# Performance work log

Hardware: AMD Instinct MI355X
Metric: run time of the kernel (lower is better)

Reference implementation:

```python
import math
import jax
import jax.numpy as jnp
from jax import lax

D_MODEL = 1024
BATCH = 2
SEQ = 8192
DEPTH = 4
DEC_BATCH = 1
DEC_SEQ = 16384

N_AB_LAYERS = (DEPTH + 1) // 2
N_CD_LAYERS = DEPTH // 2
D_FF = 4 * D_MODEL
MIX_WIDTH = 3 * D_MODEL // 2
NORM_EPS = 1e-5

RWKV_HEAD = 64
RWKV_WIDTH = D_MODEL // 2
RWKV_HEADS = RWKV_WIDTH // RWKV_HEAD
DECAY_LORA = 64
ICLR_LORA = 64
GATE_LORA = 128
RWKV_GN_EPS = 64e-5
A_IN = 3 * RWKV_WIDTH + 2 * DECAY_LORA + 2 * ICLR_LORA + GATE_LORA

SSM_HEAD = 64
SSM_WIDTH = D_MODEL
SSM_HEADS = SSM_WIDTH // SSM_HEAD
SSM_GROUPS = 2
SSM_STATE = 128
SSM_CONV = 4
SSM_CHUNK = 128
SSM_CONV_DIM = SSM_WIDTH + 2 * SSM_GROUPS * SSM_STATE
B_IN = SSM_WIDTH + SSM_CONV_DIM + 2 * SSM_HEADS
AB_IN = A_IN + B_IN

HG_HEADS = 8
HG_KDIM = 128
HG_VDIM = 64
HG_FDIM = HG_HEADS * HG_KDIM
HG_WIDTH = HG_HEADS * HG_VDIM
HG_CHUNK = 16
C_IN = 3 * HG_FDIM + 2 * HG_WIDTH

RET_HEADS = 4
RET_KDIM = 128
RET_VDIM = 256
RET_QK = RET_HEADS * RET_KDIM
RET_WIDTH = RET_HEADS * RET_VDIM
RET_CHUNK = 128
ROPE_BASE = 10000.0
D_IN = 2 * RET_QK + 2 * RET_WIDTH
CD_IN = C_IN + D_IN


def rms_norm(x, g, eps=NORM_EPS):
    xf = x.astype(jnp.float32)
    y = xf * lax.rsqrt(jnp.mean(xf * xf, axis=-1, keepdims=True) + eps)
    return (y * g.astype(jnp.float32)).astype(x.dtype)


def head_rms_norm(x, w, eps):
    xf = x.astype(jnp.float32)
    y = xf * lax.rsqrt(jnp.mean(xf * xf, axis=-1, keepdims=True) + eps)
    y = y.reshape(*x.shape[:-2], -1)
    return (y * w.astype(jnp.float32)).astype(x.dtype)


def head_group_norm(x, w, b, eps):
    xf = x.astype(jnp.float32)
    xc = xf - jnp.mean(xf, axis=-1, keepdims=True)
    y = xc * lax.rsqrt(jnp.mean(xc * xc, axis=-1, keepdims=True) + eps)
    y = y.reshape(*x.shape[:-2], -1)
    return (y * w.astype(jnp.float32) + b.astype(jnp.float32)).astype(x.dtype)


def l2_normalize(x, eps=1e-12):
    xf = x.astype(jnp.float32)
    n = jnp.sqrt(jnp.sum(xf * xf, axis=-1, keepdims=True))
    return (xf / jnp.maximum(n, eps)).astype(x.dtype)


def split_heads(t, n_heads, head_dim):
    return t.reshape(*t.shape[:-1], n_heads, head_dim)


def both_dirs(fwd, bwd):
    return jnp.concatenate([fwd, jnp.flip(bwd, axis=1)], axis=0)


def split_dirs(t):
    return both_dirs(t[:, :, 0], t[:, :, 1])


def merge_dirs(y):
    n = y.shape[0] // 2
    return y[:n] + jnp.flip(y[n:], axis=1)


def shift_prev(x):
    return jnp.pad(x, ((0, 0), (1, 0), (0, 0)))[:, :-1]


def shift_next(x):
    return jnp.pad(x, ((0, 0), (0, 1), (0, 0)))[:, 1:]


def centred_depthwise_conv(x, w, b):
    width = w.shape[0]
    left = width // 2
    T = x.shape[1]
    xp = jnp.pad(x, ((0, 0), (left, width - 1 - left), (0, 0)))
    y = b
    for j in range(width):
        y = y + xp[:, j:j + T] * w[j]
    return y


def rotary(x):
    T, half = x.shape[1], x.shape[-1] // 2
    inv_freq = ROPE_BASE ** (-jnp.arange(half, dtype=jnp.float32) / half)
    ang = jnp.arange(T, dtype=jnp.float32)[:, None] * inv_freq[None, :]
    cos = jnp.cos(ang)[:, None, :]
    sin = jnp.sin(ang)[:, None, :]
    xf = x.astype(jnp.float32)
    x1, x2 = xf[..., :half], xf[..., half:]
    return jnp.concatenate([x1 * cos - x2 * sin, x2 * cos + x1 * sin], axis=-1).astype(x.dtype)


def hgrn_lower_bounds(lb_param):
    p = jax.nn.softmax(lb_param.astype(jnp.float32), axis=1)
    return jnp.cumsum(p, axis=1) - p[:, :1]


def rwkv7_scan(r, w, k, v, kk, a):
    n, _, h, dh = r.shape

    def step(S, inp):
        r_t, w_t, k_t, v_t, kk_t, a_t = (t.astype(jnp.float32) for t in inp)
        sa = jnp.einsum("nhij,nhj->nhi", S, -kk_t)
        S = (S * w_t[:, :, None, :] + sa[:, :, :, None] * (kk_t * a_t)[:, :, None, :]
             + v_t[:, :, :, None] * k_t[:, :, None, :])
        return S, jnp.einsum("nhij,nhj->nhi", S, r_t)

    xs = tuple(jnp.moveaxis(t, 1, 0) for t in (r, w, k, v, kk, a))
    _, o = lax.scan(step, jnp.zeros((n, h, dh, dh), jnp.float32), xs)
    return jnp.moveaxis(o, 0, 1)


def ssd_chunk_scan(x, da, bm, cm):
    n, T, H, P = x.shape
    G, S = bm.shape[2], bm.shape[3]
    E, L = H // G, SSM_CHUNK
    nc = T // L
    x = x.reshape(n, nc, L, G, E, P)
    bm = bm.reshape(n, nc, L, G, S)
    cm = cm.reshape(n, nc, L, G, S)
    a_cs = jnp.cumsum(da.astype(jnp.float32).reshape(n, nc, L, G, E).transpose(0, 1, 3, 4, 2), axis=-1)
    causal = jnp.tril(jnp.ones((L, L), dtype=bool))
    seg = jnp.where(causal, a_cs[..., :, None] - a_cs[..., None, :], -jnp.inf)
    cb = jnp.einsum("nclgs,ncmgs->ncglm", cm, bm)
    y_diag = jnp.einsum("ncgelm,ncmgep->nclgep", cb[:, :, :, None] * jnp.exp(seg), x)
    states = jnp.einsum("nclgs,ncgel,nclgep->ncgeps", bm, jnp.exp(a_cs[..., -1:] - a_cs), x)
    chunk_decay = jnp.exp(a_cs[..., -1])

    def step(h, inp):
        st, dec = inp
        return h * dec[..., None, None] + st.astype(jnp.float32), h

    _, h_prev = lax.scan(step, jnp.zeros((n, G, E, P, S), jnp.float32),
                         (jnp.moveaxis(states, 1, 0), jnp.moveaxis(chunk_decay, 1, 0)))
    y_off = jnp.einsum("nclgs,ncgeps,ncgel->nclgep", cm, jnp.moveaxis(h_prev, 0, 1), jnp.exp(a_cs))
    return (y_diag + y_off).reshape(n, T, H, P)


def gla_chunk_scan(q, k, v, log_f):
    n, T, H, K = q.shape
    V, L = v.shape[-1], HG_CHUNK
    nc = T // L
    q = q.astype(jnp.float32).reshape(n, nc, L, H, K)
    k = k.astype(jnp.float32).reshape(n, nc, L, H, K)
    v = v.reshape(n, nc, L, H, V)
    b = jnp.cumsum(log_f.astype(jnp.float32).reshape(n, nc, L, H, K), axis=2)
    b_ref = b[:, :, L // 2:L // 2 + 1]
    causal = jnp.tril(jnp.ones((L, L), dtype=bool))
    attn = jnp.einsum("nclhk,ncmhk->nchlm", q * jnp.exp(b - b_ref), k * jnp.exp(b_ref - b))
    o_intra = jnp.einsum("nchlm,ncmhv->nclhv", jnp.where(causal, attn, 0.0), v)

    def step(S, inp):
        qc, kc, vc, dec = inp
        o = jnp.einsum("nlhk,nhkv->nlhv", qc, S)
        S = S * dec[..., None] + jnp.einsum("nlhk,nlhv->nhkv", kc, vc.astype(jnp.float32))
        return S, o

    xs = (jnp.moveaxis(q * jnp.exp(b), 1, 0),
          jnp.moveaxis(k * jnp.exp(b[:, :, -1:] - b), 1, 0),
          jnp.moveaxis(v, 1, 0),
          jnp.moveaxis(jnp.exp(b[:, :, -1]), 1, 0))
    _, o_inter = lax.scan(step, jnp.zeros((n, H, K, V), jnp.float32), xs)
    return (o_intra + jnp.moveaxis(o_inter, 0, 1)).reshape(n, T, H, V)


def retention_chunk_scan(q, k, v, log_gamma):
    n, T, H, K = q.shape
    V, L = v.shape[-1], RET_CHUNK
    nc = T // L
    q = q.astype(jnp.float32).reshape(n, nc, L, H, K)
    k = k.astype(jnp.float32).reshape(n, nc, L, H, K)
    v = v.reshape(n, nc, L, H, V)
    pos = jnp.arange(L, dtype=jnp.float32)
    rel = pos[:, None] - pos[None, :]
    intra_decay = jnp.exp(jnp.where(rel >= 0, rel * log_gamma[:, :, None, None], -jnp.inf))
    scores = jnp.einsum("nclhk,ncmhk->nchlm", q, k) * intra_decay[:, None]
    o_intra = jnp.einsum("nchlm,ncmhv->nclhv", scores, v)
    q_dec = q * jnp.exp((pos[:, None] + 1.0) * log_gamma[:, None, :])[:, None, :, :, None]
    k_dec = k * jnp.exp((L - 1.0 - pos)[:, None] * log_gamma[:, None, :])[:, None, :, :, None]
    chunk_decay = jnp.exp(L * log_gamma)

    def step(S, inp):
        qc, kc, vc = inp
        o = jnp.einsum("nlhk,nhkv->nlhv", qc, S)
        S = S * chunk_decay[:, :, None, None] + jnp.einsum("nlhk,nlhv->nhkv", kc, vc.astype(jnp.float32))
        return S, o

    xs = (jnp.moveaxis(q_dec, 1, 0), jnp.moveaxis(k_dec, 1, 0), jnp.moveaxis(v, 1, 0))
    _, o_inter = lax.scan(step, jnp.zeros((n, H, K, V), jnp.float32), xs)
    return (o_intra + jnp.moveaxis(o_inter, 0, 1)).reshape(n, T, H, V)


def rwkv7_mixer(u, mu, w0, w2, a0, a2, g2, k_k, k_a, r_k, gn_w, gn_b):
    bsz, T, _ = u.shape
    W = RWKV_WIDTH
    u = u + mu[0] * (shift_prev(u) - u) + mu[1] * (shift_next(u) - u)
    o1 = 3 * W
    o2 = o1 + 2 * DECAY_LORA
    o3 = o2 + 2 * ICLR_LORA
    r, k, v = u[..., :W], u[..., W:2 * W], u[..., 2 * W:o1]
    w_lo = u[..., o1:o2].reshape(bsz, T, 2, DECAY_LORA)
    a_lo = u[..., o2:o3].reshape(bsz, T, 2, ICLR_LORA)
    g = jax.nn.sigmoid(u[..., o3:]) @ g2
    w_raw = (w0 + jnp.einsum("btdr,drc->btdc", jnp.tanh(w_lo), w2)).astype(jnp.float32)
    decay = jnp.exp(-jnp.exp(-jax.nn.softplus(-w_raw) - 0.5))
    a = jax.nn.sigmoid(a0 + jnp.einsum("btdr,drc->btdc", a_lo, a2))
    kk = l2_normalize(split_heads(k * k_k, RWKV_HEADS, RWKV_HEAD))
    k_dir = k[:, :, None, :] * (1.0 + (a - 1.0) * k_a)
    rh = split_heads(r, RWKV_HEADS, RWKV_HEAD)
    vh = split_heads(v, RWKV_HEADS, RWKV_HEAD)
    o = rwkv7_scan(both_dirs(rh, rh),
                   split_dirs(split_heads(decay, RWKV_HEADS, RWKV_HEAD)),
                   split_dirs(split_heads(k_dir, RWKV_HEADS, RWKV_HEAD)),
                   both_dirs(vh, vh), both_dirs(kk, kk),
                   split_dirs(split_heads(a, RWKV_HEADS, RWKV_HEAD)))
    o = head_group_norm(merge_dirs(o), gn_w, gn_b, RWKV_GN_EPS)
    bonus = jnp.sum(rh * split_heads(k, RWKV_HEADS, RWKV_HEAD) * split_heads(r_k, RWKV_HEADS, RWKV_HEAD),
                    axis=-1, keepdims=True) * vh
    return ((o + bonus.reshape(bsz, T, W).astype(o.dtype)) * g).astype(u.dtype)


# ... rest of the reference not shown
```

## Files before the change

kernel.hip:

```cpp
#include <hip/hip_runtime.h>
#include <hip/hip_cooperative_groups.h>
#include <cstdio>
#include <cstdint>
namespace cg = cooperative_groups;

#define LAS __attribute__((address_space(3)))
typedef _Float16 h16;
typedef _Float16 h16x8 __attribute__((ext_vector_type(8)));
typedef _Float16 h16x4 __attribute__((ext_vector_type(4)));
typedef float f32x4 __attribute__((ext_vector_type(4)));

constexpr int D = 1024, FF = 4096, MIXW = 1536, MG = 16384;
constexpr int A_IN = 1920, B_IN = 2592, AB_IN = 4512, C_IN = 4096, D_IN = 3072, CD_IN = 7168;
constexpr int LDA_ = 2048, LDB_ = 2816, LDC_ = 4096, LDD_ = 3072;
constexpr int CH_R = 128, CH_M = 256, CH_H = 128, CH_T = 256;
constexpr int SUB = 8;
constexpr int NWAVES = 8, NTHR = 512;
constexpr int LDS_BYTES = 147456;
constexpr size_t MiB = 1u << 20;
constexpr size_t WS_ROT = 0, WS_DEC = 8 * MiB, WS_W = 10 * MiB, WS_HN = 43 * MiB, WS_MIX = 75 * MiB, WS_U = 123 * MiB, WS_ST = 251 * MiB, WS_O = 315 * MiB, WS_BAR = 347 * MiB, WS_END = 348 * MiB;
constexpr size_t W_IN1 = WS_W, W_IN2 = WS_W + 8 * MiB, W_OUT = WS_W + 14 * MiB, W_F1 = WS_W + 17 * MiB, W_F2 = WS_W + 25 * MiB;

struct Args { const float* in[32]; float* out; unsigned char* ws; };
enum { I_XP = 0, I_XS, I_LNMIX, I_LNFFN, I_LNFINAL, I_WOUT, I_W1, I_W2, I_ABW, I_MU, I_W0, I_RW2, I_A0, I_A2, I_G2, I_KK, I_KA, I_RK, I_GNW, I_GNB,
// ... 109 lines not shown
            const char* a2 = last ? nA : cA + (size_t)(t + 2) * kstep; const char* b2 = last ? nB : cB + (size_t)(t + 2) * kstep;
            const char* a3 = a2 + kstep; const char* b3 = b2 + kstep;
            PG8_LDB(B0, 0, 0); PG8_LDB(B1, 0, 1); PG8_SCHED; PG8_LDA(At, 0, 0); PG8_STAGE(PG8_SA(1, 1), a1 + hstep, voffA);
            PG8_WAIT_V(8); PG8_WAIT_L(0); PG8_BAR; PG8_MMA(0, 0, At, B0); PG8_MMA(0, 1, At, B1); PG8_BAR; PG8_SCHED;
            PG8_LDA(At, 0, 1); PG8_STAGE(PG8_SB(0, 0), b2, voffB); PG8_STAGE(PG8_SB(0, 1), b2 + hstep, voffB); PG8_STAGE(PG8_SA(0, 0), a2, voffA);
            PG8_WAIT_V(8); PG8_WAIT_L(0); PG8_BAR; PG8_MMA(1, 0, At, B0); PG8_MMA(1, 1, At, B1); PG8_BAR; PG8_SCHED;
            PG8_LDB(B0, 1, 0); PG8_LDB(B1, 1, 1); PG8_SCHED; PG8_LDA(At, 1, 0); PG8_STAGE(PG8_SA(0, 1), a2 + hstep, voffA);
            PG8_WAIT_V(8); PG8_WAIT_L(0); PG8_BAR; PG8_MMA(0, 0, At, B0); PG8_MMA(0, 1, At, B1); PG8_BAR; PG8_SCHED;
            PG8_LDA(At, 1, 1); PG8_STAGE(PG8_SB(1, 0), b3, voffB); PG8_STAGE(PG8_SB(1, 1), b3 + hstep, voffB); PG8_STAGE(PG8_SA(1, 0), a3, voffA);
            PG8_WAIT_V(8); PG8_WAIT_L(0); PG8_BAR; PG8_MMA(1, 0, At, B0); PG8_MMA(1, 1, At, B1); PG8_BAR; PG8_SCHED;
        }
        if (wr == 0) PG8_BAR;
        E(acc, cur, wr, wc, fr, fq);
        if (!has_next) break;
#pragma unroll
        for (int a = 0; a < 2; ++a)
#pragma unroll
            for (int b = 0; b < 2; ++b)
#pragma unroll
                for (int m = 0; m < 4; ++m)
#pragma unroll
                    for (int n = 0; n < 2; ++n) acc[a][b][m][n] = (f32x4){0.f, 0.f, 0.f, 0.f};
        cur = nxt; cA = nA; cB = nB; ++ui;
        if (wr == 1) PG8_BAR;
    }
    PG8_WAIT_V(0);
    PG8_BAR;
#undef PG8_SA
#undef PG8_SB
#undef PG8_STAGE
#undef PG8_LDA
#undef PG8_LDB
#undef PG8_MMA
#undef PG8_WAIT_V
#undef PG8_WAIT_L
#undef PG8_BAR
#undef PG8_SCHED
}
}


#define XB_TMO      128
#define XB_XCNT(j)  (256  + 64 * (j))
#define XB_XSUB(j)  (1280 + 64 * (j))
#define XB_XGEN(j)  (2304 + 64 * (j))
#define XB_TOP      3328
#define XB_TOPGEN   3392
#define XCD_BAR_WORDS 3456
#define XB_SPIN_CAP (1u << 22)
__device__ __forceinline__ unsigned xb_ld(unsigned* p)              { return __hip_atomic_load(p, __ATOMIC_RELAXED, __HIP_MEMORY_SCOPE_AGENT); }
__device__ __forceinline__ unsigned xb_add(unsigned* p, unsigned v) { return __hip_atomic_fetch_add(p, v, __ATOMIC_RELAXED, __HIP_MEMORY_SCOPE_AGENT); }
__device__ __forceinline__ unsigned xb_xcc_id() { return (unsigned)__builtin_amdgcn_s_getreg((3 << 11) | 20) & 0xFu; }
#define XB_SPIN(cond, bar) do { unsigned _sp = 0; while (cond) { __builtin_amdgcn_s_sleep(1); \
    if ((++_sp & 255u) == 0u) { if (xb_ld(&(bar)[XB_TMO])) break; if (_sp > XB_SPIN_CAP) { atomicAdd(&(bar)[XB_TMO], 1u); break; } } } } while (0)
struct XcdBarrier { unsigned* bar; unsigned x; volatile LAS unsigned* st; };
__device__ __forceinline__ XcdBarrier xcd_barrier_post(unsigned* bar, volatile LAS unsigned* st) {
    XcdBarrier b; b.bar = bar; b.x = xb_xcc_id(); b.st = st;
    if (threadIdx.x == 0) (void)xb_add(&bar[XB_XCNT(b.x)], 1u);
    return b;
}
__device__ __forceinline__ void xcd_barrier_complete(unsigned* bar, unsigned x, unsigned& nloc, unsigned& nx) {
    const unsigned G = gridDim.x * gridDim.y * gridDim.z;
    unsigned sum, cnt, mine, sp = 0u;
    for (;;) {
        sum = 0u; cnt = 0u; mine = 0u;
#pragma unroll
        for (unsigned j = 0; j < 16; ++j) { const unsigned c = xb_ld(&bar[XB_XCNT(j)]); sum += c; cnt += (c > 0u) ? 1u : 0u; mine = (j == x) ? c : mine; }
        if (sum == G) break;
        __builtin_amdgcn_s_sleep(1);
        if ((++sp & 255u) == 0u) { if (xb_ld(&bar[XB_TMO])) break; if (sp > XB_SPIN_CAP) { atomicAdd(&bar[XB_TMO], 1u); break; } }
    }
    nloc = mine > 0u ? mine : 1u; nx = cnt > 0u ? cnt : 1u;
}
__device__ __forceinline__ void xcd_barrier(const XcdBarrier& b) {
    asm volatile("s_waitcnt vmcnt(0)" ::: "memory");
    __syncthreads();
    if (threadIdx.x == 0) {
        unsigned* bar = b.bar;
        __builtin_amdgcn_s_waitcnt(0);
        unsigned nloc = b.st[0], nx = b.st[1];
        if (nloc == 0u) { xcd_barrier_complete(bar, b.x, nloc, nx); b.st[0] = nloc; b.st[1] = nx; }
        const unsigned old = xb_add(&bar[XB_XSUB(b.x)], 1u);
        const unsigned gen = old / nloc;
        if (old + 1u == (gen + 1u) * nloc) {
            __builtin_amdgcn_fence(__ATOMIC_RELEASE, "agent");
            asm volatile("s_waitcnt vmcnt(0)" ::: "memory");
            const unsigned og = xb_add(&bar[XB_TOP], 1u);
            const unsigned tg = og / nx;
            if (og + 1u == (tg + 1u) * nx) xb_add(&bar[XB_TOPGEN], 1u);
            else XB_SPIN(xb_ld(&bar[XB_TOPGEN]) == tg, bar);
            __builtin_amdgcn_fence(__ATOMIC_ACQUIRE, "agent");
            xb_add(&bar[XB_XGEN(b.x)], 1u);
            asm volatile("s_waitcnt vmcnt(0)" ::: "memory");
        } else {
            XB_SPIN(xb_ld(&bar[XB_XGEN(b.x)]) == gen, bar);
            __builtin_amdgcn_fence(__ATOMIC_ACQUIRE, "agent");
            asm volatile("s_waitcnt vmcnt(0)" ::: "memory");
        }
    }
    __syncthreads();
}

struct Ctx {
    const float* in[32]; LAS unsigned char* lds; int tid, lane, wave, gw, ngw, gtid, ngt;
    int layer, j, grp, nseq, T;
    const float* hsrc; float* hdst;
    unsigned char* ws;
};
#define IN(k) (C.in[k])

__device__ __forceinline__ void transpose_item(const float* W, int ldw, int c0, int nvalid, int K, int Npad, h16* WT, LAS float* scr, int item, int lane) {
    const int nblk = Npad / 32, kb = item / nblk, nb = item % nblk, k0 = 64 * kb, n0 = 32 * nb;
    const int n = n0 + (lane & 31);
#pragma unroll 8
    for (int i = 0; i < 32; ++i) { const int kk = 2 * i + (lane >> 5); scr[kk * 33 + (lane & 31)] = (n < nvalid) ? W[(size_t)(k0 + kk) * ldw + c0 + n] : 0.f; }
    WAVE_SYNC();
    const int c = lane & 7;
#pragma unroll
    for (int jj = 0; jj < 4; ++jj) { const int nn = (lane >> 3) + 8 * jj; const LAS float* s = scr + (8 * c) * 33 + nn;
        h16x8 o;
#pragma unroll
        for (int e = 0; e < 8; ++e) o[e] = (h16)s[e * 33];
        *(h16x8*)(WT + (size_t)(n0 + nn) * K + k0 + 8 * c) = o; }
    WAVE_SYNC();
}
__device__ __forceinline__ void phase_weights(Ctx& C) {
    LAS float* scr = (LAS float*)(C.lds + C.wave * 12288);
    const int layer = C.layer, j = C.j;
    const bool ab = (layer & 1) == 0;
    const float* Win = ab ? IN(I_ABW) + (size_t)j * D * AB_IN : IN(I_CDW) + (size_t)j * D * CD_IN;
    const int ldw = ab ? AB_IN : CD_IN;
    const int n1 = ab ? A_IN : C_IN, n1p = ab ? LDA_ : LDC_, n2 = ab ? B_IN : D_IN, n2p = ab ? LDB_ : LDD_;
    const int it1 = (D / 64) * (n1p / 32), it2 = (D / 64) * (n2p / 32), it3 = (MIXW / 64) * (D / 32), it4 = (D / 64) * (FF / 32), it5 = (FF / 64) * (D / 32);
    const int total = it1 + it2 + it3 + it4 + it5;
    for (int it = C.gw; it < total; it += C.ngw) {
        int r = it;
        if (r < it1) { transpose_item(Win, ldw, 0, n1, D, n1p, (h16*)(C.ws + W_IN1), scr, r, C.lane); continue; } r -= it1;
        if (r < it2) { transpose_item(Win, ldw, n1, n2, D, n2p, (h16*)(C.ws + W_IN2), scr, r, C.lane); continue; } r -= it2;
        if (r < it3) { transpose_item(IN(I_WOUT) + (size_t)layer * MIXW * D, D, 0, D, MIXW, D, (h16*)(C.ws + W_OUT), scr, r, C.lane); continue; } r -= it3;
        if (r < it4) { transpose_item(IN(I_W1) + (size_t)layer * D * FF, FF, 0, FF, D, FF, (h16*)(C.ws + W_F1), scr, r, C.lane); continue; } r -= it4;
        transpose_item(IN(I_W2) + (size_t)layer * FF * D, D, 0, D, FF, D, (h16*)(C.ws + W_F2), scr, r, C.lane);
    }
    if (layer == 0) {
        float* rot = (float*)(C.ws + WS_ROT);
        for (int idx = C.gtid; idx < 16384 * 64; idx += C.ngt) { const int t = idx >> 6, i = idx & 63;
            const float invf = exp2f(-(float)i * (13.287712379549449f / 64.f)); const float ang = (float)t * invf;
            rot[t * 128 + i] = cosf(ang); rot[t * 128 + 64 + i] = sinf(ang); }
    }
}
__device__ __forceinline__ void phase_norm(Ctx& C, const float* src, const float* gain, h16* dst) {
    const f32x4 g0 = ((const f32x4*)gain)[C.lane], g1 = ((const f32x4*)gain)[64 + C.lane], g2 = ((const f32x4*)gain)[128 + C.lane], g3 = ((const f32x4*)gain)[192 + C.lane];
    for (int m = C.gw; m < MG; m += C.ngw) {
        const f32x4* xr = (const f32x4*)(src + (size_t)m * D) + C.lane;
        f32x4 v[4]; float s = 0.f;
#pragma unroll
        for (int q = 0; q < 4; ++q) { v[q] = xr[64 * q]; s += (v[q].x * v[q].x + v[q].y * v[q].y) + (v[q].z * v[q].z + v[q].w * v[q].w); }
        const float rstd = rsqrtf(wave_sum(s) * (1.f / D) + 1e-5f);
        v[0] = v[0] * g0 * rstd; v[1] = v[1] * g1 * rstd; v[2] = v[2] * g2 * rstd; v[3] = v[3] * g3 * rstd;
        h16x4* o = (h16x4*)(dst + (size_t)m * D) + C.lane;
#pragma unroll
        for (int q = 0; q < 4; ++q) { h16x4 w; w[0] = (h16)v[q].x; w[1] = (h16)v[q].y; w[2] = (h16)v[q].z; w[3] = (h16)v[q].w; o[64 * q] = w; }
    }
}
__device__ __forceinline__ void phase_final_norm(Ctx& C, float* io, const float* gain) {
    const f32x4 g0 = ((const f32x4*)gain)[C.lane], g1 = ((const f32x4*)gain)[64 + C.lane], g2 = ((const f32x4*)gain)[128 + C.lane], g3 = ((const f32x4*)gain)[192 + C.lane];
    for (int m = C.gw; m < 2 * MG; m += C.ngw) {
        f32x4* xr = (f32x4*)(io + (size_t)m * D) + C.lane;
        f32x4 v[4]; float s = 0.f;
#pragma unroll
        for (int q = 0; q < 4; ++q) { v[q] = xr[64 * q]; s += (v[q].x * v[q].x + v[q].y * v[q].y) + (v[q].z * v[q].z + v[q].w * v[q].w); }
        const float rstd = rsqrtf(wave_sum(s) * (1.f / D) + 1e-5f);
        xr[0] = v[0] * g0 * rstd; xr[64] = v[1] * g1 * rstd; xr[128] = v[2] * g2 * rstd; xr[192] = v[3] * g3 * rstd;
    }
}

template <int KS, int MODE, int NT>
__device__ __forceinline__ void rwkv_lora(Ctx& C, int col0, const float* Wl, const float* bias, h16* outp, int ldo, int noff) {
    const int lane = C.lane, fr = lane & 15, fq = lane >> 4, w = C.wave, T = C.T;
    const h16* U = (const h16*)(C.ws + WS_U);
    const float* mu0p = IN(I_MU) + (size_t)C.j * 2 * A_IN, *mu1p = mu0p + A_IN;
    h16x8 bf[NT][KS];
#pragma unroll
    for (int nt = 0; nt < NT; ++nt)
#pragma unroll
        for (int ks = 0; ks < KS; ++ks)
#pragma unroll
            for (int e = 0; e < 8; ++e) bf[nt][ks][e] = (h16)Wl[(size_t)(ks * 32 + fq * 8 + e) * 512 + w * 64 + noff + nt * 16 + fr];
    float bv[NT];
#pragma unroll
    for (int nt = 0; nt < NT; ++nt) bv[nt] = bias ? bias[w * 64 + noff + nt * 16 + fr] : 0.f;
    for (int tile = blockIdx.x; tile < MG / 16; tile += gridDim.x) {
        f32x4 acc[NT];
#pragma unroll
        for (int nt = 0; nt < NT; ++nt) acc[nt] = (f32x4){0.f, 0.f, 0.f, 0.f};
        const int tok = tile * 16 + fr, t = tok % T;
#pragma unroll
        for (int ks = 0; ks < KS; ++ks) {
            const int c = col0 + ks * 32 + fq * 8;
            const h16* up = U + (size_t)tok * LDA_ + c;
            const h16x8 cur = *(const h16x8*)up;
            h16x8 prv, nxt;
#pragma unroll
            for (int e = 0; e < 8; ++e) { prv[e] = (h16)0.f; nxt[e] = (h16)0.f; }
            if (t > 0) prv = *(const h16x8*)(up - LDA_);
            if (t < T - 1) nxt = *(const h16x8*)(up + LDA_);
            h16x8 af;
#pragma unroll
            for (int e = 0; e < 8; ++e) { const float x = (float)cur[e]; float y = x + mu0p[c + e] * ((float)prv[e] - x) + mu1p[c + e] * ((float)nxt[e] - x);
                if (MODE == 0) y = tanhf(y); else if (MODE == 2) y = sigm(y);
                af[e] = (h16)y; }
#pragma unroll
            for (int nt = 0; nt < NT; ++nt) acc[nt] = __builtin_amdgcn_mfma_f32_16x16x32_f16(af, bf[nt][ks], acc[nt], 0, 0, 0);
        }
#pragma unroll
        for (int nt = 0; nt < NT; ++nt)
#pragma unroll
            for (int e = 0; e < 4; ++e) { const int otok = tile * 16 + fq * 4 + e, n = w * 64 + noff + nt * 16 + fr; float y = acc[nt][e] + bv[nt];
                if (MODE == 0) y = sigm(y) * 0.6065306597126334f; else if (MODE == 1) y = sigm(y);
                outp[(size_t)otok * ldo + n] = (h16)y; }
    }
}
__device__ __forceinline__ void rwkv_pre(Ctx& C) {
    h16* U2 = (h16*)(C.ws + WS_U + 64 * MiB); h16* G = (h16*)(C.ws + WS_MIX) + 512;
    const int j = C.j;
    for (int d = 0; d < 2; ++d) {
        rwkv_lora<2, 0, 4>(C, 1536 + 64 * d, IN(I_RW2) + (size_t)(j * 2 + d) * 64 * 512, IN(I_W0) + (size_t)(j * 2 + d) * 512, U2 + d * 1024, 2048, 0);
        rwkv_lora<2, 1, 4>(C, 1664 + 64 * d, IN(I_A2) + (size_t)(j * 2 + d) * 64 * 512, IN(I_A0) + (size_t)(j * 2 + d) * 512, U2 + d * 1024 + 512, 2048, 0);
    }
    for (int hf = 0; hf < 2; ++hf) rwkv_lora<4, 2, 2>(C, 1792, IN(I_G2) + (size_t)j * 128 * 512, nullptr, G, MIXW, hf * 32);
}
template <int PASS>
__device__ __forceinline__ void rwkv_scan(Ctx& C) {
    const int lane = C.lane, T = C.T, NC = T / CH_R, j = C.j;
    const int nunits = C.nseq * 2 * NC * 8;
    const h16* U = (const h16*)(C.ws + WS_U); const h16* U2 = (const h16*)(C.ws + WS_U + 64 * MiB);
    LAS float* wl = (LAS float*)(C.lds + C.wave * 12288);
    const float* mu0p = IN(I_MU) + (size_t)j * 2 * A_IN, *mu1p = mu0p + A_IN;
    for (int unit = C.gw; unit < nunits; unit += C.ngw) {
        const int hd = unit & 7; int r = unit >> 3; const int c = r % NC; r /= NC; const int dir = r & 1, b = r >> 1;
        const int col = hd * 64 + lane;
        const float m0r = mu0p[col], m1r = mu1p[col], m0k = mu0p[512 + col], m1k = mu1p[512 + col], m0v = mu0p[1024 + col], m1v = mu1p[1024 + col];
        const float kkw = IN(I_KK)[j * 512 + col], kaw = IN(I_KA)[j * 512 + col];
        float* slot = (float*)(C.ws + WS_ST) + (size_t)((((b * 2 + dir) * NC + c) * 8) + hd) * 8192;
        float S[64], P[64];
        if (PASS == 1) {
            int ln = lane; asm volatile("" : "+v"(ln));
#pragma unroll
            for (int q = 0; q < 64; ++q) { S[q] = 0.f; P[q] = (q == ln) ? 1.f : 0.f; }
        } else {
#pragma unroll
            for (int q = 0; q < 16; ++q) { const f32x4 v = *(const f32x4*)(slot + lane * 64 + q * 4); S[4 * q] = v.x; S[4 * q + 1] = v.y; S[4 * q + 2] = v.z; S[4 * q + 3] = v.w; }
        }
        h16* outp = (dir == 0) ? (h16*)(C.ws + WS_MIX) : (h16*)(C.ws + WS_O);
        const int ldo = (dir == 0) ? MIXW : 512;
#pragma unroll 1
        for (int sub = 0; sub < CH_R / SUB; ++sub) {
#pragma unroll 1
            for (int s = 0; s < SUB; ++s) {
                const int p = c * CH_R + sub * SUB + s, t = dir ? T - 1 - p : p; const size_t tok = (size_t)b * T + t;
                const h16* ur = U + tok * LDA_ + col;
                const float rc = (float)ur[0], kc = (float)ur[512], vc = (float)ur[1024];
                float rp = 0.f, kp = 0.f, vp = 0.f, rn = 0.f, kn = 0.f, vn = 0.f;
                if (t > 0) { rp = (float)ur[-LDA_]; kp = (float)ur[512 - LDA_]; vp = (float)ur[1024 - LDA_]; }
                if (t < T - 1) { rn = (float)ur[LDA_]; kn = (float)ur[512 + LDA_]; vn = (float)ur[1024 + LDA_]; }
                const float rr = rc + m0r * (rp - rc) + m1r * (rn - rc), kk_ = kc + m0k * (kp - kc) + m1k * (kn - kc), vv = vc + m0v * (vp - vc) + m1v * (vn - vc);
                const float e = (float)U2[tok * 2048 + dir * 1024 + col], av = (float)U2[tok * 2048 + dir * 1024 + 512 + col];
                const float wdec = __expf(-e);
                const float kx = kk_ * kkw; const float n2 = wave_sum(kx * kx); const float kkn = kx / fmaxf(sqrtf(n2), 1e-12f);
                LAS float* q = wl + s * 384;
                q[lane] = wdec; q[64 + lane] = kkn; q[128 + lane] = kkn * av; q[192 + lane] = kk_ * (1.f + (av - 1.f) * kaw); q[256 + lane] = rr; q[320 + lane] = vv;
            }
            WAVE_SYNC();
#pragma unroll 1
            for (int s = 0; s < SUB; ++s) {
                const LAS f32x4* q = (const LAS f32x4*)(wl + s * 384);
                const float vv = wl[s * 384 + 320 + lane];
                float sa0 = 0.f, sa1 = 0.f, sp0 = 0.f, sp1 = 0.f;
#pragma unroll
                for (int k4 = 0; k4 < 16; ++k4) { const f32x4 kk4 = q[16 + k4];
                    sa0 += S[4 * k4] * kk4.x + S[4 * k4 + 2] * kk4.z; sa1 += S[4 * k4 + 1] * kk4.y + S[4 * k4 + 3] * kk4.w;
                    if (PASS == 1) { sp0 += P[4 * k4] * kk4.x + P[4 * k4 + 2] * kk4.z; sp1 += P[4 * k4 + 1] * kk4.y + P[4 * k4 + 3] * kk4.w; }
                    if ((k4 & 3) == 3) __builtin_amdgcn_sched_barrier(0); }
                const float sa = -(sa0 + sa1), sp = -(sp0 + sp1);
                float o0 = 0.f, o1 = 0.f;
#pragma unroll
                for (int k4 = 0; k4 < 16; ++k4) { const f32x4 w4 = q[k4], b4 = q[32 + k4], d4 = q[48 + k4];
                    S[4 * k4] = S[4 * k4] * w4.x + sa * b4.x + vv * d4.x; S[4 * k4 + 1] = S[4 * k4 + 1] * w4.y + sa * b4.y + vv * d4.y;
                    S[4 * k4 + 2] = S[4 * k4 + 2] * w4.z + sa * b4.z + vv * d4.z; S[4 * k4 + 3] = S[4 * k4 + 3] * w4.w + sa * b4.w + vv * d4.w;
                    if (PASS == 1) { P[4 * k4] = P[4 * k4] * w4.x + sp * b4.x; P[4 * k4 + 1] = P[4 * k4 + 1] * w4.y + sp * b4.y; P[4 * k4 + 2] = P[4 * k4 + 2] * w4.z + sp * b4.z; P[4 * k4 + 3] = P[4 * k4 + 3] * w4.w + sp * b4.w; }
                    else { const f32x4 r4 = q[64 + k4]; o0 += S[4 * k4] * r4.x + S[4 * k4 + 2] * r4.z; o1 += S[4 * k4 + 1] * r4.y + S[4 * k4 + 3] * r4.w; }
                    if ((k4 & 1) == 1) __builtin_amdgcn_sched_barrier(0); }
                if (PASS == 2) { const int p = c * CH_R + sub * SUB + s, t = dir ? T - 1 - p : p; outp[((size_t)b * T + t) * ldo + col] = (h16)(o0 + o1); }
            }
            WAVE_SYNC();
        }
        if (PASS == 1) {
#pragma unroll
            for (int q = 0; q < 16; ++q) { *(f32x4*)(slot + lane * 64 + q * 4) = (f32x4){S[4 * q], S[4 * q + 1], S[4 * q + 2], S[4 * q + 3]};
                *(f32x4*)(slot + 4096 + lane * 64 + q * 4) = (f32x4){P[4 * q], P[4 * q + 1], P[4 * q + 2], P[4 * q + 3]}; }
        }
    }
}
__device__ __forceinline__ void rwkv_cross(Ctx& C) {
    const int T = C.T, NC = T / CH_R, nchains = C.nseq * 16, tid = C.tid;
    LAS float* Cs = (LAS float*)C.lds; LAS float* Ps = Cs + 64 * 65;
    const int i = tid >> 3, jg = tid & 7;
    for (int chain = blockIdx.x; chain < nchains; chain += gridDim.x) {
        const int hd = chain & 7, dir = (chain >> 3) & 1, b = chain >> 4;
        float cr[8];
#pragma unroll
        for (int k = 0; k < 8; ++k) cr[k] = 0.f;
        for (int c = 0; c < NC; ++c) {
            float* base = (float*)(C.ws + WS_ST) + (size_t)((((b * 2 + dir) * NC + c) * 8) + hd) * 8192;
            const f32x4 s0 = *(const f32x4*)(base + i * 64 + jg * 8), s1 = *(const f32x4*)(base + i * 64 + jg * 8 + 4);
            const f32x4 p0 = *(const f32x4*)(base + 4096 + tid * 8), p1 = *(const f32x4*)(base + 4096 + tid * 8 + 4);
            *(LAS f32x4*)(Ps + tid * 8) = p0; *(LAS f32x4*)(Ps + tid * 8 + 4) = p1;
#pragma unroll
            for (int k = 0; k < 8; ++k) Cs[i * 65 + jg * 8 + k] = cr[k];
            *(f32x4*)(base + i * 64 + jg * 8) = (f32x4){cr[0], cr[1], cr[2], cr[3]}; *(f32x4*)(base + i * 64 + jg * 8 + 4) = (f32x4){cr[4], cr[5], cr[6], cr[7]};
            __syncthreads();
            float nr[8] = {s0.x, s0.y, s0.z, s0.w, s1.x, s1.y, s1.z, s1.w};
#pragma unroll 8
            for (int m = 0; m < 64; ++m) { const float cm = Cs[i * 65 + m]; const f32x4 a0 = *(const LAS f32x4*)(Ps + m * 64 + jg * 8), a1 = *(const LAS f32x4*)(Ps + m * 64 + jg * 8 + 4);
                nr[0] += cm * a0.x; nr[1] += cm * a0.y; nr[2] += cm * a0.z; nr[3] += cm * a0.w; nr[4] += cm * a1.x; nr[5] += cm * a1.y; nr[6] += cm * a1.z; nr[7] += cm * a1.w; }
            __syncthreads();
#pragma unroll
            for (int k = 0; k < 8; ++k) cr[k] = nr[k];
        }
    }
}
__device__ __forceinline__ void rwkv_final(Ctx& C) {
    const int lane = C.lane, T = C.T, j = C.j, c0 = lane * 8;
    const h16* U = (const h16*)(C.ws + WS_U); h16* MIX = (h16*)(C.ws + WS_MIX); const h16* O = (const h16*)(C.ws + WS_O);
    const float* mu0p = IN(I_MU) + (size_t)j * 2 * A_IN, *mu1p = mu0p + A_IN;
    for (int tok = C.gw; tok < MG; tok += C.ngw) {
        const int t = tok % T;
        const h16x8 of = *(const h16x8*)(MIX + (size_t)tok * MIXW + c0), ob = *(const h16x8*)(O + (size_t)tok * 512 + c0), gg = *(const h16x8*)(MIX + (size_t)tok * MIXW + 512 + c0);
        float o[8], s = 0.f;
#pragma unroll
        for (int e = 0; e < 8; ++e) { o[e] = (float)of[e] + (float)ob[e]; s += o[e]; }
        s += __shfl_xor(s, 1); s += __shfl_xor(s, 2); s += __shfl_xor(s, 4);
        const float mean = s * (1.f / 64.f); float v2 = 0.f;
#pragma unroll
        for (int e = 0; e < 8; ++e) { o[e] -= mean; v2 += o[e] * o[e]; }
        v2 += __shfl_xor(v2, 1); v2 += __shfl_xor(v2, 2); v2 += __shfl_xor(v2, 4);
        const float rstd = rsqrtf(v2 * (1.f / 64.f) + 64e-5f);
        float rv[3][8];
#pragma unroll
        for (int part = 0; part < 3; ++part) {
            const h16* up = U + (size_t)tok * LDA_ + part * 512 + c0;
            const h16x8 cur = *(const h16x8*)up; h16x8 prv, nxt;
#pragma unroll
            for (int e = 0; e < 8; ++e) { prv[e] = (h16)0.f; nxt[e] = (h16)0.f; }
            if (t > 0) prv = *(const h16x8*)(up - LDA_);
            if (t < T - 1) nxt = *(const h16x8*)(up + LDA_);
#pragma unroll
            for (int e = 0; e < 8; ++e) { const float x = (float)cur[e]; rv[part][e] = x + mu0p[part * 512 + c0 + e] * ((float)prv[e] - x) + mu1p[part * 512 + c0 + e] * ((float)nxt[e] - x); }
        }
        float rk = 0.f;
#pragma unroll
        for (int e = 0; e < 8; ++e) rk += rv[0][e] * rv[1][e] * IN(I_RK)[j * 512 + c0 + e];
        rk += __shfl_xor(rk, 1); rk += __shfl_xor(rk, 2); rk += __shfl_xor(rk, 4);
        h16x8 w;
#pragma unroll
        for (int e = 0; e < 8; ++e) { const float y = o[e] * rstd * IN(I_GNW)[j * 512 + c0 + e] + IN(I_GNB)[j * 512 + c0 + e]; w[e] = (h16)((y + rk * rv[2][e]) * (float)gg[e]); }
        *(h16x8*)(MIX + (size_t)tok * MIXW + c0) = w;
    }
}

enum { MX_MAMBA = 0, MX_HGRN = 1, MX_RET = 2 };
template <int MX> struct MXC;
template <> struct MXC<MX_MAMBA> { static constexpr int CH = CH_M, NH = 16, LDU = LDB_; };
template <> struct MXC<MX_HGRN>  { static constexpr int CH = CH_H, NH = 8,  LDU = LDC_; };
template <> struct MXC<MX_RET>   { static constexpr int CH = CH_T, NH = 16, LDU = LDD_; };

__device__ __forceinline__ float ret_gamma(Ctx& C, int dir, int head) { return __expf(-__expf(IN(I_RETLD)[(C.j * 2 + dir) * 4 + head])); }

__device__ __forceinline__ void mamba_pre(Ctx& C) {
    const int T = C.T, j = C.j;
    const h16* U = (const h16*)(C.ws + WS_U); h16* BC = (h16*)(C.ws + WS_U + 88 * MiB); float* DT = (float*)(C.ws + WS_U + 104 * MiB); h16* XS = (h16*)(C.ws + WS_ST + 32 * MiB);
    const float* cw = IN(I_CONVW) + (size_t)j * 4 * 1536; const float* cb = IN(I_CONVB) + (size_t)j * 1536;
    for (int idx = C.gtid; idx < MG * 192; idx += C.ngt) {
        const int tok = idx / 192, q = idx - tok * 192, t = tok % T, c = q * 8;
        float acc[8];
#pragma unroll
        for (int e = 0; e < 8; ++e) acc[e] = cb[c + e];
#pragma unroll
        for (int jj = 0; jj < 4; ++jj) { const int tt = t + jj - 2;
            if (tt >= 0 && tt < T) { const h16x8 x = *(const h16x8*)(U + (size_t)(tok + jj - 2) * LDB_ + 1024 + c);
#pragma unroll
                for (int e = 0; e < 8; ++e) acc[e] += cw[jj * 1536 + c + e] * (float)x[e]; } }
        h16x8 w;
#pragma unroll
        for (int e = 0; e < 8; ++e) w[e] = (h16)silu(acc[e]);
        if (c < 1024) *(h16x8*)(XS + (size_t)tok * 1024 + c) = w; else *(h16x8*)(BC + (size_t)tok * 512 + (c - 1024)) = w;
    }
    for (int idx = C.gtid; idx < MG * 32; idx += C.ngt) { const int tok = idx >> 5, q = idx & 31;
        const float x = (float)U[(size_t)tok * LDB_ + 2560 + q] + IN(I_DTB)[j * 32 + q];
        const float dt = (x > 20.f) ? x : log1pf(expf(x)); const float da = -dt * expf(IN(I_ALOG)[j * 32 + q]);
        DT[(size_t)tok * 64 + q] = dt; DT[(size_t)tok * 64 + 32 + q] = da; }
}

constexpr int MC_OFF = 0, MB_OFF = 17408, MX_OFF = 36864, MG_OFF = 110592, MA_OFF = 119808;
__device__ __forceinline__ void mamba_stage_bc(Ctx& C, LAS h16* dst, bool transposed, int colbase, int b, int dir, int p0) {
    const int T = C.T, m = C.tid >> 3, i0 = (C.tid & 7) * 16;
    const int p = p0 + m, t = dir ? T - 1 - p : p; const size_t tok = (size_t)b * T + t;
    const h16* BC = (const h16*)(C.ws + WS_U + 88 * MiB);
    const h16x8 x1 = *(const h16x8*)(BC + tok * 512 + colbase + i0), x2 = *(const h16x8*)(BC + tok * 512 + colbase + i0 + 8);
    if (!transposed) { *(LAS h16x8*)(dst + m * 136 + i0) = x1; *(LAS h16x8*)(dst + m * 136 + i0 + 8) = x2; }
    else {
#pragma unroll
        for (int e = 0; e < 8; ++e) { dst[(i0 + e) * 72 + m] = x1[e]; dst[(i0 + 8 + e) * 72 + m] = x2[e]; } }
}
template <bool WEIGHTED>
__device__ __forceinline__ void mamba_stage_xt(Ctx& C, LAS h16* Xt, const LAS float* As, int g, int b, int dir, int p0, int lbase) {
    const int T = C.T; const h16* XS = (const h16*)(C.ws + WS_ST + 32 * MiB); const float* DT = (const float*)(C.ws + WS_U + 104 * MiB);
#pragma unroll 2
    for (int q = 0; q < 8; ++q) { const int it = C.tid + 512 * q, m = it >> 6, cb = it & 63, hl = cb >> 3;
        const int p = p0 + m, t = dir ? T - 1 - p : p; const size_t tok = (size_t)b * T + t;
        const h16x8 x = *(const h16x8*)(XS + tok * 1024 + g * 512 + cb * 8);
        float sc = DT[tok * 64 + dir * 16 + g * 8 + hl];
        if (WEIGHTED) sc *= __expf(As[hl * 256 + 255] - As[hl * 256 + lbase + m]);
#pragma unroll
        for (int e = 0; e < 8; ++e) Xt[(cb * 8 + e) * 72 + m] = (h16)((float)x[e] * sc); }
}
__device__ __forceinline__ void mamba_cum_decay(Ctx& C, LAS float* As, int g, int b, int dir, int c) {
    const int T = C.T, lane = C.lane, w = C.wave; const float* DT = (const float*)(C.ws + WS_U + 104 * MiB);
    float d[4]; float s = 0.f;
#pragma unroll
    for (int i = 0; i < 4; ++i) { const int p = c * 256 + 4 * lane + i, t = dir ? T - 1 - p : p; d[i] = DT[((size_t)b * T + t) * 64 + 32 + dir * 16 + g * 8 + w]; s += d[i]; d[i] = s; }
    float inc = s;
#pragma unroll
    for (int off = 1; off < 64; off <<= 1) { const float tv = __shfl_up(inc, off); if (lane >= off) inc += tv; }
    const float ex = inc - s;
#pragma unroll
    for (int i = 0; i < 4; ++i) As[w * 256 + 4 * lane + i] = ex + d[i];
}
__device__ __forceinline__ void mamba_mfma_pass1(Ctx& C) {
    const int T = C.T, NCH = T / 256, nunits = C.nseq * 2 * NCH * 2, lane = C.lane, w = C.wave, fr = lane & 15, fq = lane >> 4;
    LAS h16* Bt = (LAS h16*)(C.lds + MB_OFF); LAS h16* Xt = (LAS h16*)(C.lds + MX_OFF); LAS float* As = (LAS float*)(C.lds + MA_OFF);
    for (int unit = blockIdx.x; unit < nunits; unit += gridDim.x) {
        const int g = unit & 1; int r = unit >> 1; const int c = r % NCH; r /= NCH; const int dir = r & 1, b = r >> 1;
        __syncthreads();
        mamba_cum_decay(C, As, g, b, dir, c);
        f32x4 acc[8][4];
#pragma unroll
        for (int mt = 0; mt < 8; ++mt)
#pragma unroll
            for (int nt = 0; nt < 4; ++nt) acc[mt][nt] = (f32x4){0.f, 0.f, 0.f, 0.f};
#pragma unroll 1
        for (int jb = 0; jb < 4; ++jb) {
            __syncthreads();
            mamba_stage_bc(C, Bt, true, g * 128, b, dir, c * 256 + 64 * jb);
            mamba_stage_xt<true>(C, Xt, As, g, b, dir, c * 256 + 64 * jb, 64 * jb);
            __syncthreads();
#pragma unroll
            for (int ks = 0; ks < 2; ++ks) {
                h16x8 bx[4];
#pragma unroll
                for (int nt = 0; nt < 4; ++nt) bx[nt] = *(const LAS h16x8*)(Xt + (64 * w + 16 * nt + fr) * 72 + ks * 32 + fq * 8);
#pragma unroll
                for (int mt = 0; mt < 8; ++mt) { const h16x8 a = *(const LAS h16x8*)(Bt + (16 * mt + fr) * 72 + ks * 32 + fq * 8);
#pragma unroll
                    for (int nt = 0; nt < 4; ++nt) acc[mt][nt] = __builtin_amdgcn_mfma_f32_16x16x32_f16(a, bx[nt], acc[mt][nt], 0, 0, 0); }
            }
        }
        const int slot = (((b * 2 + dir) * NCH + c) * 16) + g * 8 + w;
        h16* Hg = (h16*)(C.ws + WS_ST) + (size_t)slot * 8192;
#pragma unroll
        for (int mt = 0; mt < 8; ++mt)
#pragma unroll
            for (int nt = 0; nt < 4; ++nt) { h16x4 v; v[0] = (h16)acc[mt][nt][0]; v[1] = (h16)acc[mt][nt][1]; v[2] = (h16)acc[mt][nt][2]; v[3] = (h16)acc[mt][nt][3];
                *(h16x4*)(Hg + (size_t)(16 * nt + fr) * 128 + 16 * mt + fq * 4) = v; }
        if (lane == 0) ((float*)(C.ws + WS_DEC))[slot] = __expf(As[w * 256 + 255]);
    }
}
__device__ __forceinline__ void mamba_mfma_cross(Ctx& C) {
    const int T = C.T, NCH = T / 256, nchains = C.nseq * 2 * 16;
    const float* DEC = (const float*)(C.ws + WS_DEC);
    for (int idx = C.gtid; idx < nchains * 1024; idx += C.ngt) {
        const int chain = idx >> 10, e8 = (idx & 1023) * 8, hd = chain & 15, dir = (chain >> 4) & 1, b = chain >> 5;
        float carry[8];
#pragma unroll
        for (int e = 0; e < 8; ++e) carry[e] = 0.f;
#pragma unroll 2
        for (int c = 0; c < NCH; ++c) { const int slot = (((b * 2 + dir) * NCH + c) * 16) + hd; h16* p = (h16*)(C.ws + WS_ST) + (size_t)slot * 8192 + e8;
            const h16x8 sl = *(const h16x8*)p; const float d = DEC[slot]; h16x8 o;
#pragma unroll
            for (int e = 0; e < 8; ++e) { o[e] = (h16)carry[e]; carry[e] = d * carry[e] + (float)sl[e]; }
            *(h16x8*)p = o; }
    }
}
__device__ __forceinline__ void mamba_mfma_pass2(Ctx& C) {
    const int T = C.T, NCH = T / 256, nunits = C.nseq * 2 * NCH * 2, lane = C.lane, w = C.wave, fr = lane & 15, fq = lane >> 4;
    LAS h16* Cs = (LAS h16*)(C.lds + MC_OFF); LAS h16* Bs = (LAS h16*)(C.lds + MB_OFF); LAS h16* Xt = (LAS h16*)(C.lds + MX_OFF); LAS h16* Gs = (LAS h16*)(C.lds + MG_OFF); LAS float* As = (LAS float*)(C.lds + MA_OFF);
    for (int unit = blockIdx.x; unit < nunits; unit += gridDim.x) {
        const int g = unit & 1; int r = unit >> 1; const int c = r % NCH; r /= NCH; const int dir = r & 1, b = r >> 1;
        const int hd = g * 8 + w;
        __syncthreads();
        mamba_cum_decay(C, As, g, b, dir, c);
        const int slot = (((b * 2 + dir) * NCH + c) * 16) + hd;
        const h16* Hg = (const h16*)(C.ws + WS_ST) + (size_t)slot * 8192;
        h16* outp; int ldo; if (dir == 0) { outp = (h16*)(C.ws + WS_MIX) + 512; ldo = MIXW; } else { outp = (h16*)(C.ws + WS_O); ldo = 1024; }
#pragma unroll 1
        for (int ib = 0; ib < 4; ++ib) {
            f32x4 acc[4][4];
#pragma unroll
            for (int mt = 0; mt < 4; ++mt)
#pragma unroll
                for (int nt = 0; nt < 4; ++nt) acc[mt][nt] = (f32x4){0.f, 0.f, 0.f, 0.f};
#pragma unroll 1
            for (int jb = 0; jb <= ib; ++jb) {
                __syncthreads();
                if (jb == 0) mamba_stage_bc(C, Cs, false, 256 + g * 128, b, dir, c * 256 + 64 * ib);
                mamba_stage_bc(C, Bs, false, g * 128, b, dir, c * 256 + 64 * jb);
                mamba_stage_xt<false>(C, Xt, As, g, b, dir, c * 256 + 64 * jb, 0);
                __syncthreads();
                if (jb == 0) {
#pragma unroll
                    for (int ks = 0; ks < 4; ++ks) { h16x8 hf[4];
#pragma unroll
                        for (int nt = 0; nt < 4; ++nt) hf[nt] = *(const h16x8*)(Hg + (size_t)(16 * nt + fr) * 128 + ks * 32 + fq * 8);
#pragma unroll
                        for (int mt = 0; mt < 4; ++mt) { const h16x8 a = *(const LAS h16x8*)(Cs + (16 * mt + fr) * 136 + ks * 32 + fq * 8);
#pragma unroll
                            for (int nt = 0; nt < 4; ++nt) acc[mt][nt] = __builtin_amdgcn_mfma_f32_16x16x32_f16(a, hf[nt], acc[mt][nt], 0, 0, 0); } }
#pragma unroll
                    for (int mt = 0; mt < 4; ++mt)
#pragma unroll
                        for (int jj = 0; jj < 4; ++jj) { const float rs = __expf(As[w * 256 + 64 * ib + 16 * mt + fq * 4 + jj]);
#pragma unroll
                            for (int nt = 0; nt < 4; ++nt) acc[mt][nt][jj] *= rs; }
                }
                {
                    const int gm = w >> 1, gn = w & 1;
                    f32x4 g0 = (f32x4){0.f, 0.f, 0.f, 0.f}, g1 = (f32x4){0.f, 0.f, 0.f, 0.f};
#pragma unroll
                    for (int ks = 0; ks < 4; ++ks) { const h16x8 a = *(const LAS h16x8*)(Cs + (16 * gm + fr) * 136 + ks * 32 + fq * 8);
                        const h16x8 k0 = *(const LAS h16x8*)(Bs + (32 * gn + fr) * 136 + ks * 32 + fq * 8), k1 = *(const LAS h16x8*)(Bs + (32 * gn + 16 + fr) * 136 + ks * 32 + fq * 8);
                        g0 = __builtin_amdgcn_mfma_f32_16x16x32_f16(a, k0, g0, 0, 0, 0); g1 = __builtin_amdgcn_mfma_f32_16x16x32_f16(a, k1, g1, 0, 0, 0); }
#pragma unroll
                    for (int jj = 0; jj < 4; ++jj) { const int l = 16 * gm + fq * 4 + jj; Gs[l * 72 + 32 * gn + fr] = (h16)g0[jj]; Gs[l * 72 + 32 * gn + 16 + fr] = (h16)g1[jj]; }
                }
                __syncthreads();
#pragma unroll
                for (int ks = 0; ks < 2; ++ks) {
                    h16x8 bx[4];
#pragma unroll
                    for (int nt = 0; nt < 4; ++nt) bx[nt] = *(const LAS h16x8*)(Xt + (64 * w + 16 * nt + fr) * 72 + ks * 32 + fq * 8);
                    const LAS float* Am = As + w * 256 + 64 * jb + ks * 32 + fq * 8;
                    const f32x4 am0 = *(const LAS f32x4*)Am, am1 = *(const LAS f32x4*)(Am + 4);
                    const float am[8] = {am0.x, am0.y, am0.z, am0.w, am1.x, am1.y, am1.z, am1.w};
                    const int Mb = 64 * jb + ks * 32 + fq * 8;
#pragma unroll
                    for (int mt = 0; mt < 4; ++mt) { const int l = 16 * mt + fr, Lg = 64 * ib + l; const float Al = As[w * 256 + Lg];
                        const h16x8 gr = *(const LAS h16x8*)(Gs + l * 72 + ks * 32 + fq * 8); h16x8 a;
#pragma unroll
                        for (int e = 0; e < 8; ++e) a[e] = (h16)((Mb + e <= Lg) ? (float)gr[e] * __expf(Al - am[e]) : 0.f);
#pragma unroll
                        for (int nt = 0; nt < 4; ++nt) acc[mt][nt] = __builtin_amdgcn_mfma_f32_16x16x32_f16(a, bx[nt], acc[mt][nt], 0, 0, 0); }
                }
            }
#pragma unroll
            for (int mt = 0; mt < 4; ++mt)
#pragma unroll
                for (int jj = 0; jj < 4; ++jj) { const int Lg = 64 * ib + 16 * mt + fq * 4 + jj; const int p = c * 256 + Lg, t = dir ? T - 1 - p : p; h16* op = outp + ((size_t)b * T + t) * ldo + hd * 64 + fr;
#pragma unroll
                    for (int nt = 0; nt < 4; ++nt) op[16 * nt] = (h16)acc[mt][nt][jj]; }
        }
    }
}

template <int MX, int PASS>
__device__ __forceinline__ void diag_scan(Ctx& C) {
    constexpr int CH = MXC<MX>::CH, NH = MXC<MX>::NH, LDU = MXC<MX>::LDU;
    const int lane = C.lane, T = C.T, NC = T / CH, j = C.j;
    const int nunits = C.nseq * 2 * NC * NH;
    const h16* U = (const h16*)(C.ws + WS_U);
    const h16* BC = (const h16*)(C.ws + WS_U + 88 * MiB); const float* DT = (const float*)(C.ws + WS_U + 104 * MiB);
    const float* ROT = (const float*)(C.ws + WS_ROT);
    float* DEC = (float*)(C.ws + WS_DEC);
    LAS float* wl = (LAS float*)(C.lds + C.wave * 12288);
    for (int unit = C.gw; unit < nunits; unit += C.ngw) {
        const int hd = unit % NH; int r = unit / NH; const int c = r % NC; r /= NC; const int dir = r & 1, b = r >> 1;
        const int slotid = ((b * 2 + dir) * NC + c) * NH + hd;
        float* slot = (float*)(C.ws + WS_ST) + (size_t)slotid * 8192;
        float S[128];
        if (PASS == 1) {
#pragma unroll
            for (int q = 0; q < 128; ++q) S[q] = 0.f;
        } else {
#pragma unroll
            for (int q = 0; q < 128; ++q) S[q] = slot[q * 64 + lane];
        }
        float k0 = 0.f, k1 = 0.f, k2 = 0.f, k3 = 0.f, k4c = 0.f, gam = 1.f, dprod = 1.f, D0 = 1.f, D1 = 1.f;
        h16* outp; int ldo, ocol;
        if (MX == MX_MAMBA) { const int cc = hd * 64 + lane; const float* cw = IN(I_CONVW) + (size_t)j * 4 * 1536; k0 = cw[cc]; k1 = cw[1536 + cc]; k2 = cw[2 * 1536 + cc]; k3 = cw[3 * 1536 + cc]; k4c = IN(I_CONVB)[j * 1536 + cc];
            ocol = hd * 64 + lane; if (dir == 0) { outp = (h16*)(C.ws + WS_MIX) + 512; ldo = MIXW; } else { outp = (h16*)(C.ws + WS_O); ldo = 1024; } }
        else if (MX == MX_HGRN) {
            if (j == 1) { const float* lb = IN(I_HGLB); const int f0 = hd * 128 + lane;
                k0 = sigm(lb[(dir * 2 + 1) * 1024 + f0] - lb[(dir * 2 + 0) * 1024 + f0]); k1 = sigm(lb[(dir * 2 + 1) * 1024 + f0 + 64] - lb[(dir * 2 + 0) * 1024 + f0 + 64]); }
            ocol = hd * 64 + lane; if (dir == 0) { outp = (h16*)(C.ws + WS_MIX); ldo = MIXW; } else { outp = (h16*)(C.ws + WS_O); ldo = 512; } }
        else { gam = ret_gamma(C, dir, hd >> 2);
            ocol = hd * 64 + lane; if (dir == 0) { outp = (h16*)(C.ws + WS_MIX) + 512; ldo = MIXW; } else { outp = (h16*)(C.ws + WS_O); ldo = 1024; } }
#pragma unroll 1
        for (int sub = 0; sub < CH / SUB; ++sub) {
#pragma unroll
            for (int s = 0; s < SUB; ++s) {
                const int p = c * CH + sub * SUB + s, t = dir ? T - 1 - p : p; const size_t tok = (size_t)b * T + t;
                const h16* ur = U + tok * LDU;
                LAS float* q = wl + s * 384;
                if (MX == MX_MAMBA) {
                    const int g = hd >> 3; const h16* bc = BC + tok * 512 + g * 128 + lane;
                    q[lane] = (float)bc[0]; q[64 + lane] = (float)bc[64];
                    if (PASS == 2) { q[128 + lane] = (float)bc[256]; q[192 + lane] = (float)bc[320]; }
                    const h16* xp = ur + 1024 + hd * 64 + lane;
                    float acc = k4c + k2 * (float)xp[0];
                    if (t >= 2) acc += k0 * (float)xp[-2 * LDU];
                    if (t >= 1) acc += k1 * (float)xp[-LDU];
                    if (t < T - 1) acc += k3 * (float)xp[LDU];
                    const float dt = DT[tok * 64 + dir * 16 + hd], dA = DT[tok * 64 + 32 + dir * 16 + hd];
                    q[256 + lane] = silu(acc) * dt; q[320] = dA; dprod *= dA;
                } else if (MX == MX_HGRN) {
                    const h16* fp = ur + 1024 + dir * 1024 + hd * 128 + lane;
                    const float f0 = k0 + (1.f - k0) * sigm((float)fp[0]), f1 = k1 + (1.f - k1) * sigm((float)fp[64]);
                    q[lane] = f0; q[64 + lane] = f1; D0 *= f0; D1 *= f1;
                    if (PASS == 2) { q[128 + lane] = (float)ur[hd * 128 + lane]; q[192 + lane] = (float)ur[hd * 128 + 64 + lane]; }
                    q[256 + lane] = (float)ur[3072 + hd * 64 + lane];
                } else {
                    const int h = hd >> 2; const float cs = ROT[t * 128 + lane], sn = ROT[t * 128 + 64 + lane];
// ... 336 lines not shown
```

Measured before the change: 15.69 ms.

## Split RWKV cross-chunk state scan across row-group blocks and prefetch next chunk

The RWKV inter-chunk state propagation used to give each (batch, direction, head) chain to a single block, with each thread computing 8 state elements through a 64-step dot loop. It now splits every chain into 8 row-group units, so eight times as many blocks run the serial scan, and each thread computes one element. The next chunk's P matrix and local state are loaded from global memory while the current chunk is computed, hiding load latency on the serial critical path. In exchange, every block reloads the full 64x64 P matrix per chunk, which adds redundant global traffic.

```diff
diff --git a/kernel.hip b/kernel.hip
--- a/kernel.hip
+++ b/kernel.hip
@@ -435,30 +435,28 @@
     }
 }
 __device__ __forceinline__ void rwkv_cross(Ctx& C) {
-    const int T = C.T, NC = T / CH_R, nchains = C.nseq * 16, tid = C.tid;
-    LAS float* Cs = (LAS float*)C.lds; LAS float* Ps = Cs + 64 * 65;
-    const int i = tid >> 3, jg = tid & 7;
-    for (int chain = blockIdx.x; chain < nchains; chain += gridDim.x) {
-        const int hd = chain & 7, dir = (chain >> 3) & 1, b = chain >> 4;
-        float cr[8];
-#pragma unroll
-        for (int k = 0; k < 8; ++k) cr[k] = 0.f;
+    const int T = C.T, NC = T / CH_R, nunits = C.nseq * 16 * 8, tid = C.tid;
+    LAS float* Cs = (LAS float*)C.lds; LAS float* Ps = Cs + 512;
+    const int il = tid >> 6, jc = tid & 63;
+    for (int unit = blockIdx.x; unit < nunits; unit += gridDim.x) {
+        const int chain = unit >> 3, rg = unit & 7, hd = chain & 7, dir = (chain >> 3) & 1, b = chain >> 4;
+        const int i = rg * 8 + il;
+        float* base = (float*)(C.ws + WS_ST) + (size_t)((((b * 2 + dir) * NC) * 8) + hd) * 8192;
+        float cr = 0.f;
+        f32x4 p0 = *(const f32x4*)(base + 4096 + tid * 8), p1 = *(const f32x4*)(base + 4096 + tid * 8 + 4); float sl = base[i * 64 + jc];
+        __syncthreads();
         for (int c = 0; c < NC; ++c) {
-            float* base = (float*)(C.ws + WS_ST) + (size_t)((((b * 2 + dir) * NC + c) * 8) + hd) * 8192;
-            const f32x4 s0 = *(const f32x4*)(base + i * 64 + jg * 8), s1 = *(const f32x4*)(base + i * 64 + jg * 8 + 4);
-            const f32x4 p0 = *(const f32x4*)(base + 4096 + tid * 8), p1 = *(const f32x4*)(base + 4096 + tid * 8 + 4);
-            *(LAS f32x4*)(Ps + tid * 8) = p0; *(LAS f32x4*)(Ps + tid * 8 + 4) = p1;
-#pragma unroll
-            for (int k = 0; k < 8; ++k) Cs[i * 65 + jg * 8 + k] = cr[k];
-            *(f32x4*)(base + i * 64 + jg * 8) = (f32x4){cr[0], cr[1], cr[2], cr[3]}; *(f32x4*)(base + i * 64 + jg * 8 + 4) = (f32x4){cr[4], cr[5], cr[6], cr[7]};
+            float* cb = base + (size_t)c * 8 * 8192;
+            *(LAS f32x4*)(Ps + tid * 8) = p0; *(LAS f32x4*)(Ps + tid * 8 + 4) = p1; Cs[il * 64 + jc] = cr;
+            cb[i * 64 + jc] = cr;
             __syncthreads();
-            float nr[8] = {s0.x, s0.y, s0.z, s0.w, s1.x, s1.y, s1.z, s1.w};
-#pragma unroll 8
-            for (int m = 0; m < 64; ++m) { const float cm = Cs[i * 65 + m]; const f32x4 a0 = *(const LAS f32x4*)(Ps + m * 64 + jg * 8), a1 = *(const LAS f32x4*)(Ps + m * 64 + jg * 8 + 4);
-                nr[0] += cm * a0.x; nr[1] += cm * a0.y; nr[2] += cm * a0.z; nr[3] += cm * a0.w; nr[4] += cm * a1.x; nr[5] += cm * a1.y; nr[6] += cm * a1.z; nr[7] += cm * a1.w; }
+            float nr = sl;
+            if (c + 1 < NC) { const float* nb = cb + 8 * 8192; p0 = *(const f32x4*)(nb + 4096 + tid * 8); p1 = *(const f32x4*)(nb + 4096 + tid * 8 + 4); sl = nb[i * 64 + jc]; }
+#pragma unroll
+            for (int m4 = 0; m4 < 16; ++m4) { const f32x4 cm = *(const LAS f32x4*)(Cs + il * 64 + m4 * 4);
+                nr += cm.x * Ps[(m4 * 4) * 64 + jc]; nr += cm.y * Ps[(m4 * 4 + 1) * 64 + jc]; nr += cm.z * Ps[(m4 * 4 + 2) * 64 + jc]; nr += cm.w * Ps[(m4 * 4 + 3) * 64 + jc]; }
             __syncthreads();
-#pragma unroll
-            for (int k = 0; k < 8; ++k) cr[k] = nr[k];
+            cr = nr;
         }
     }
 }
```

Result: faster. 14.90 ms (-5.0%).
